# Performance work log

Hardware: AMD Instinct MI355X
Metric: run time of the kernel (lower is better)

The kernel has to match this reference:

```python
"""One inference step of a 2-layer chunk-causal streaming encoder (interleaved Conformer-conv / sliding-window-GQA-with-sinks layers, each with a parallel 4-head memory cross-attention group), run for two request groups that share every weight.

Inputs
  x_prompt     (BATCH, SEQ, D_MODEL)       first SEQ frames of BATCH new streams (positions 0..SEQ-1)
  x_sample     (DEC_BATCH, DEC_SEQ, D_MODEL) next frames of DEC_BATCH running streams (positions PAST_LEN..)
  state_conv   (N_CONV_LAYERS, DEC_BATCH, CONV_WIDTH-1, CONV_CH)   last 30 depthwise-conv input rows
  cache_swa_k  (N_ATTN_LAYERS, DEC_BATCH, WINDOW, N_KV, HEAD_DIM)  newest WINDOW rotated key rows
  cache_swa_v  (N_ATTN_LAYERS, DEC_BATCH, WINDOW, N_KV, HEAD_DIM)  newest WINDOW value rows
  cache_mem_k  (DEPTH, DEC_BATCH, N_MEM, N_XH, XHEAD_DIM)          per-layer memory keys
  cache_mem_v  (DEPTH, DEC_BATCH, N_MEM, N_XH, XHEAD_DIM)          per-layer memory values
  mem_prompt   (BATCH, N_MEM, D_MODEL)     memory tokens of the prompt group
  weights: norm_g, w_in_conv, conv_w, conv_b, ln_g, ln_b, w_in_attn, sinks, w_mem_kv, w_out, final_g

Output tuple
  y_prompt            (BATCH, SEQ, D_MODEL)
  y_sample            (DEC_BATCH, DEC_SEQ, D_MODEL)
  new_conv_prompt     (N_CONV_LAYERS, BATCH, CONV_WIDTH-1, CONV_CH)
  new_conv_sample     (N_CONV_LAYERS, DEC_BATCH, CONV_WIDTH-1, CONV_CH)
  new_swa_k_prompt    (N_ATTN_LAYERS, BATCH, WINDOW, N_KV, HEAD_DIM)
  new_swa_v_prompt    (N_ATTN_LAYERS, BATCH, WINDOW, N_KV, HEAD_DIM)
  new_swa_k_sample    (N_ATTN_LAYERS, DEC_BATCH, WINDOW, N_KV, HEAD_DIM)
  new_swa_v_sample    (N_ATTN_LAYERS, DEC_BATCH, WINDOW, N_KV, HEAD_DIM)
  new_mem_k_prompt    (DEPTH, BATCH, N_MEM, N_XH, XHEAD_DIM)
  new_mem_v_prompt    (DEPTH, BATCH, N_MEM, N_XH, XHEAD_DIM)
"""
import math
import jax, jax.numpy as jnp
from jax import lax

D_MODEL = 1024
BATCH = 2
SEQ = 16384
DEPTH = 2
DEC_BATCH = 16
DEC_SEQ = 64
PAST_LEN = 2048

CHUNK = 64
N_MEM = 256
CONV_CH = D_MODEL
CONV_WIDTH = 31
N_Q = 16
N_KV = 2
HEAD_DIM = 64
G = N_Q // N_KV
WINDOW = 128
WIN_CHUNKS = WINDOW // CHUNK
ROPE_THETA = 10000.0
N_XH = 4
XHEAD_DIM = 128
X_WIDTH = N_XH * XHEAD_DIM
N_CONV_LAYERS = (DEPTH + 1) // 2
N_ATTN_LAYERS = DEPTH // 2
ATTN_Q = N_Q * HEAD_DIM
ATTN_KV = N_KV * HEAD_DIM
CONV_IN = 3 * CONV_CH + 2 * X_WIDTH
ATTN_IN = 2 * ATTN_Q + 2 * ATTN_KV + 2 * X_WIDTH
BRANCH_W = CONV_CH + X_WIDTH
RMS_EPS = 1e-6
LN_EPS = 1e-5


def rms_norm(x, g):
    xf = x.astype(jnp.float32)
    y = xf * lax.rsqrt(jnp.mean(xf * xf, axis=-1, keepdims=True) + RMS_EPS)
    return (y * g.astype(jnp.float32)).astype(x.dtype)


def layer_norm(x, g, b):
    xf = x.astype(jnp.float32)
    mu = jnp.mean(xf, axis=-1, keepdims=True)
    xc = xf - mu
    y = xc * lax.rsqrt(jnp.mean(xc * xc, axis=-1, keepdims=True) + LN_EPS)
    return (y * g.astype(jnp.float32) + b.astype(jnp.float32)).astype(x.dtype)


def rope(x, pos):
    half = HEAD_DIM // 2
    inv = ROPE_THETA ** (-jnp.arange(half, dtype=jnp.float32) / half)
    ang = pos.astype(jnp.float32)[:, None] * inv[None, :]
    cos = jnp.cos(ang)[:, None, :]
    sin = jnp.sin(ang)[:, None, :]
    xf = x.astype(jnp.float32)
    x1, x2 = xf[..., :half], xf[..., half:]
    return jnp.concatenate([x1 * cos - x2 * sin, x2 * cos + x1 * sin], axis=-1).astype(x.dtype)


def sink_softmax(s, sink):
    sink = jnp.broadcast_to(sink.astype(jnp.float32), s.shape[:-1] + (1,))
    return jax.nn.softmax(jnp.concatenate([s, sink], axis=-1), axis=-1)[..., :-1]


def swa_banded(q, k, v, sinks):
    B, S = q.shape[:2]
    nc = S // CHUNK
    pad = WIN_CHUNKS * CHUNK
    L = (WIN_CHUNKS + 1) * CHUNK
    kp = jnp.pad(k, ((0, 0), (pad, 0), (0, 0), (0, 0))).reshape(B, nc + WIN_CHUNKS, CHUNK, N_KV, HEAD_DIM)
    vp = jnp.pad(v, ((0, 0), (pad, 0), (0, 0), (0, 0))).reshape(B, nc + WIN_CHUNKS, CHUNK, N_KV, HEAD_DIM)
    kb = jnp.concatenate([kp[:, j:j + nc] for j in range(WIN_CHUNKS + 1)], axis=2)
    vb = jnp.concatenate([vp[:, j:j + nc] for j in range(WIN_CHUNKS + 1)], axis=2)
    qb = q.reshape(B, nc, CHUNK, N_KV, G, HEAD_DIM)
    s = jnp.einsum('bcqkgd,bcjkd->bckgqj', qb, kb).astype(jnp.float32) * (1.0 / math.sqrt(HEAD_DIM))
    key_chunk = jnp.arange(nc)[:, None] - WIN_CHUNKS + jnp.arange(L)[None, :] // CHUNK
    valid = (key_chunk >= 0)[None, :, None, None, None, :]
    s = jnp.where(valid, s, -jnp.inf)
    p = sink_softmax(s, sinks.reshape(1, 1, N_KV, G, 1, 1))
    o = jnp.einsum('bckgqj,bcjkd->bcqkgd', p.astype(vb.dtype), vb)
    return o.reshape(B, S, ATTN_Q)


def swa_with_past(q, kk, vv, sinks):
    B, T = q.shape[:2]
    qb = q.reshape(B, T, N_KV, G, HEAD_DIM)
    s = jnp.einsum('btkgd,bjkd->bkgtj', qb, kk).astype(jnp.float32) * (1.0 / math.sqrt(HEAD_DIM))
    p = sink_softmax(s, sinks.reshape(1, N_KV, G, 1, 1))
    o = jnp.einsum('bkgtj,bjkd->btkgd', p.astype(vv.dtype), vv)
    return o.reshape(B, T, ATTN_Q)


def depthwise_causal(u_ext, w, b):
    out = lax.conv_general_dilated(u_ext, w[:, None, :].astype(u_ext.dtype), window_strides=(1,),
                                   padding='VALID', dimension_numbers=('NWC', 'WIO', 'NWC'),
                                   feature_group_count=CONV_CH)
    return out + b.astype(out.dtype)


def mem_cross_attn(q, mk, mv):
    B, T = q.shape[:2]
    s = jnp.einsum('bthd,bmhd->bhtm', q, mk).astype(jnp.float32) * (1.0 / math.sqrt(XHEAD_DIM))
    p = jax.nn.softmax(s, axis=-1)
    o = jnp.einsum('bhtm,bmhd->bthd', p.astype(mv.dtype), mv)
    return o.reshape(B, T, X_WIDTH)


def trunk(x, pos, mem_k, mem_v, conv_hist, swa_k_hist, swa_v_hist,
          norm_g, w_in_conv, conv_w, conv_b, ln_g, ln_b, w_in_attn, sinks, w_out, final_g):
    B, T = x.shape[:2]
    new_conv, new_k, new_v = [], [], []
    for i in range(DEPTH):
        j = i // 2
        h = rms_norm(x, norm_g[i])
        if i % 2 == 0:
            p = h @ w_in_conv[j]
            a, bg, z, xq, xz = jnp.split(p, [CONV_CH, 2 * CONV_CH, 3 * CONV_CH, 3 * CONV_CH + X_WIDTH], axis=-1)
            u = a * jax.nn.sigmoid(bg)
            hist = jnp.zeros((B, CONV_WIDTH - 1, CONV_CH), u.dtype) if conv_hist is None else conv_hist[j].astype(u.dtype)
            u_ext = jnp.concatenate([hist, u], axis=1)
            c = depthwise_causal(u_ext, conv_w[j], conv_b[j])
            mix = jax.nn.silu(layer_norm(c, ln_g[j], ln_b[j])) * jax.nn.silu(z)
            new_conv.append(u_ext[:, -(CONV_WIDTH - 1):])
        else:
            p = h @ w_in_attn[j]
            q, k, v, z, xq, xz = jnp.split(
                p, [ATTN_Q, ATTN_Q + ATTN_KV, ATTN_Q + 2 * ATTN_KV, 2 * ATTN_Q + 2 * ATTN_KV,
                    2 * ATTN_Q + 2 * ATTN_KV + X_WIDTH], axis=-1)
            q = rope(q.reshape(B, T, N_Q, HEAD_DIM), pos)
            k = rope(k.reshape(B, T, N_KV, HEAD_DIM), pos)
            v = v.reshape(B, T, N_KV, HEAD_DIM)
            if swa_k_hist is None:
                o = swa_banded(q, k, v, sinks[j])
                new_k.append(k[:, -WINDOW:])
                new_v.append(v[:, -WINDOW:])
            else:
                kk = jnp.concatenate([swa_k_hist[j].astype(k.dtype), k], axis=1)
                vv = jnp.concatenate([swa_v_hist[j].astype(v.dtype), v], axis=1)
                o = swa_with_past(q, kk, vv, sinks[j])
                new_k.append(kk[:, -WINDOW:])
                new_v.append(vv[:, -WINDOW:])
            mix = o * jax.nn.silu(z)
        xo = mem_cross_attn(xq.reshape(B, T, N_XH, XHEAD_DIM), mem_k[i].astype(xq.dtype),
                            mem_v[i].astype(xq.dtype)) * jax.nn.silu(xz)
        x = x + jnp.concatenate([mix, xo], axis=-1) @ w_out[i]
    return rms_norm(x, final_g), jnp.stack(new_conv), jnp.stack(new_k), jnp.stack(new_v)


def setup_inputs(seed: int = 0) -> dict:
    key = jax.random.key(seed)
    ks = jax.random.split(key, 20)
    f32 = jnp.float32

    def nrm(k, shape, s):
        return jax.random.normal(k, shape, f32) * s

    return {
        'x_prompt': nrm(ks[0], (BATCH, SEQ, D_MODEL), 1.0),
        'x_sample': nrm(ks[1], (DEC_BATCH, DEC_SEQ, D_MODEL), 1.0),
        'state_conv': nrm(ks[2], (N_CONV_LAYERS, DEC_BATCH, CONV_WIDTH - 1, CONV_CH), 0.5),
        'cache_swa_k': nrm(ks[3], (N_ATTN_LAYERS, DEC_BATCH, WINDOW, N_KV, HEAD_DIM), 1.0),
        'cache_swa_v': nrm(ks[4], (N_ATTN_LAYERS, DEC_BATCH, WINDOW, N_KV, HEAD_DIM), 1.0),
        'cache_mem_k': nrm(ks[5], (DEPTH, DEC_BATCH, N_MEM, N_XH, XHEAD_DIM), 1.0),
        'cache_mem_v': nrm(ks[6], (DEPTH, DEC_BATCH, N_MEM, N_XH, XHEAD_DIM), 1.0),
        'mem_prompt': nrm(ks[7], (BATCH, N_MEM, D_MODEL), 1.0),
        'norm_g': 1.0 + nrm(ks[8], (DEPTH, D_MODEL), 0.02),
        'w_in_conv': nrm(ks[9], (N_CONV_LAYERS, D_MODEL, CONV_IN), D_MODEL ** -0.5),
        'conv_w': nrm(ks[10], (N_CONV_LAYERS, CONV_WIDTH, CONV_CH), CONV_WIDTH ** -0.5),
        'conv_b': nrm(ks[11], (N_CONV_LAYERS, CONV_CH), 0.01),
        'ln_g': 1.0 + nrm(ks[12], (N_CONV_LAYERS, CONV_CH), 0.02),
        'ln_b': nrm(ks[13], (N_CONV_LAYERS, CONV_CH), 0.01),
        'w_in_attn': nrm(ks[14], (N_ATTN_LAYERS, D_MODEL, ATTN_IN), D_MODEL ** -0.5),
        'sinks': nrm(ks[15], (N_ATTN_LAYERS, N_Q), 1.0),
        'w_mem_kv': nrm(ks[16], (DEPTH, D_MODEL, 2 * X_WIDTH), D_MODEL ** -0.5),
        'w_out': nrm(ks[17], (DEPTH, BRANCH_W, D_MODEL), BRANCH_W ** -0.5),
        'final_g': 1.0 + nrm(ks[18], (D_MODEL,), 0.02),
    }


def reference(x_prompt, x_sample, state_conv, cache_swa_k, cache_swa_v, cache_mem_k, cache_mem_v,
              mem_prompt, norm_g, w_in_conv, conv_w, conv_b, ln_g, ln_b, w_in_attn, sinks,
              w_mem_kv, w_out, final_g):
    kv = jnp.einsum('bmd,lde->lbme', mem_prompt, w_mem_kv)
    mem_k_p = kv[..., :X_WIDTH].reshape(DEPTH, BATCH, N_MEM, N_XH, XHEAD_DIM)
    mem_v_p = kv[..., X_WIDTH:].reshape(DEPTH, BATCH, N_MEM, N_XH, XHEAD_DIM)

    pos_p = jnp.arange(x_prompt.shape[1], dtype=jnp.int32)
    y_prompt, conv_p, k_p, v_p = trunk(x_prompt, pos_p, mem_k_p, mem_v_p, None, None, None,
                                       norm_g, w_in_conv, conv_w, conv_b, ln_g, ln_b, w_in_attn,
                                       sinks, w_out, final_g)

    pos_s = PAST_LEN + jnp.arange(x_sample.shape[1], dtype=jnp.int32)
    y_sample, conv_s, k_s, v_s = trunk(x_sample, pos_s, cache_mem_k, cache_mem_v, state_conv,
                                       cache_swa_k, cache_swa_v,
                                       norm_g, w_in_conv, conv_w, conv_b, ln_g, ln_b, w_in_attn,
                                       sinks, w_out, final_g)
    return (y_prompt, y_sample, conv_p, conv_s, k_p, v_p, k_s, v_s, mem_k_p, mem_v_p)
```

## Files before the change

### kernel.hip

```cpp
#include <hip/hip_runtime.h>
#include <hip/hip_cooperative_groups.h>
#include <cstdio>
#include <cstdint>
namespace cg = cooperative_groups;
namespace pg8 {
#define PG8_LAS __attribute__((address_space(3)))
typedef unsigned short bf16_t;
typedef short bf16x8 __attribute__((ext_vector_type(8)));
typedef float f32x4 __attribute__((ext_vector_type(4)));
typedef unsigned u32x4 __attribute__((ext_vector_type(4)));
constexpr int BM = 256, BK = 64, HALF = 128, HTB = HALF * BK * 2  , STAGE_BYTES = 8 * HTB, NXCD = 8, WGM = 8;

__host__ __device__ __forceinline__ int lds_byte(int r, int c) { const int st = (r >> 4) * 2 + (c >> 5), rr = r & 15, cc = c & 31, ob = rr * 64 + cc * 2; return st * 1024 + (ob ^ (((ob >> 9) & 1) << 5)); }
__host__ __device__ __forceinline__ void stage_rc(int b, int& R, int& C) { const int st = b / 1024, sb = b % 1024, swz = sb ^ (((sb >> 9) & 1) << 5); R = (st >> 1) * 16 + swz / 64; C = (st & 1) * 32 + (swz % 64) / 2; }
__host__ __device__ __forceinline__ int perm32(int rho) { const int n = rho >> 4, i = rho & 15; return 8 * (i >> 2) + 4 * n + (i & 3); }

struct Unit { int pm, pn, ko, ix; };
struct Gemm { const bf16_t* A; const bf16_t* Bt; int M, N, K, ld; };

struct StaticOrder {
    int nM, nN, nwg, G, c;
    __host__ __device__ void init(int M, int N, int G_, int c_) { nM = M / BM; nN = N / BM; nwg = nM * nN; G = G_; c = c_; }
    __host__ __device__ bool next(int i, Unit& u) const {
        const long L = (long)i * G + c; if (L >= nwg) return false;
// ... 117 lines not shown
    if constexpr (Epi::AFTER_DRAIN) { E.fused(acc, cur, wr, wc, fr, fq, lds, wid, lane); S.done(cur); }
#undef PG8_SA
#undef PG8_SB
#undef PG8_STAGE
#undef PG8_LDA
#undef PG8_LDB
#undef PG8_MMA
#undef PG8_WAIT_V
#undef PG8_WAIT_L
#undef PG8_BAR
#undef PG8_SCHED
}
}


#define LAS __attribute__((address_space(3)))
#define DI __device__ __forceinline__
using pg8::bf16_t; using pg8::bf16x8; using pg8::f32x4; using pg8::u32x4;
typedef short s16x4 __attribute__((ext_vector_type(4)));
typedef float f32x16 __attribute__((ext_vector_type(16)));
typedef float f32x2 __attribute__((ext_vector_type(2)));
typedef unsigned u32x2 __attribute__((ext_vector_type(2)));
typedef __bf16 bf16x2_t __attribute__((ext_vector_type(2)));

constexpr int TP = 32768, TSMP = 1024, TT = TP + TSMP;
constexpr int DM = 1024;
constexpr int NTHR = 512;
constexpr float LOG2E = 1.4426950408889634f;
constexpr float QSCALE = 0.125f * LOG2E;
constexpr float XSCALE = 0.08838834764831845f * LOG2E;
constexpr size_t MiB = 1u << 20;
constexpr size_t WS_PART = 416 * MiB;
constexpr size_t WS_CTL = 31 * MiB, CTL_BYTES = 65536;
constexpr size_t WS_PS = 28 * MiB;
constexpr size_t WS_WC = 0, WS_WA = 8 * MiB, WS_WO = 15 * MiB, WS_WM = 21 * MiB, WS_MP = 25 * MiB, WS_MK = 26 * MiB, WS_MV = 27 * MiB;
constexpr size_t WS_H = 32 * MiB, WS_U = 98 * MiB, WS_Z = 164 * MiB, WS_XQ = 230 * MiB, WS_XZ = 263 * MiB, WS_A2 = 296 * MiB, WS_K = 395 * MiB, WS_V = 404 * MiB, WS_END = 432 * MiB;
constexpr size_t O_Y = 0, O_CONVP = 34603008, O_CONVS = 34664448, O_KP = 35155968, O_VP = 35188736, O_KS = 35221504, O_VS = 35483648, O_MKP = 35745792, O_MVP = 36270080, O_TOTAL = 36794368;
constexpr int LDS_BYTES = 147456;

struct Args {
    const float* in[19]; float* out; unsigned char* ws; int ph_lo, ph_hi;
};

DI unsigned pk2(float lo, float hi) { f32x2 v = {lo, hi}; bf16x2_t b = __builtin_convertvector(v, bf16x2_t); return __builtin_bit_cast(unsigned, b); }
DI float bflo(unsigned u) { return __uint_as_float(u << 16); }
DI float bfhi(unsigned u) { return __uint_as_float(u & 0xffff0000u); }
DI float sigmoidf_(float x) { return __builtin_amdgcn_rcpf(1.0f + __expf(-x)); }
DI float siluf_(float x) { return x * sigmoidf_(x); }
DI u32x4 pack8(f32x4 a, f32x4 b) { u32x4 w; w.x = pk2(a[0], a[1]); w.y = pk2(a[2], a[3]); w.z = pk2(b[0], b[1]); w.w = pk2(b[2], b[3]); return w; }
DI u32x4 pack8f(const float* s) { f32x4 a = *(const f32x4*)s, b = *(const f32x4*)(s + 4); return pack8(a, b); }
DI float wave_sum(float v) {
#pragma unroll
    for (int o = 1; o < 64; o <<= 1) v += __shfl_xor(v, o);
    return v;
}

#define ROWLOOP _Pragma("unroll") for (int ai = 0; ai < 2; ++ai) _Pragma("unroll") for (int m = 0; m < 4; ++m)
#define ROWDEF const int row = row0 + ai * 128 + m * 16;
#define RSRDEF float rsr; if (rs_lds) rsr = rs_lds[u.ix * 256 + (row & 255)]; else { const f32x4* pp = (const f32x4*)(PS + (size_t)row * 16); const f32x4 p0 = pp[0], p1 = pp[1], p2 = pp[2], p3 = pp[3]; \
    const float ssum = ((p0[0] + p0[1]) + (p0[2] + p0[3])) + ((p1[0] + p1[1]) + (p1[2] + p1[3])) + ((p2[0] + p2[1]) + (p2[2] + p2[3])) + ((p3[0] + p3[1]) + (p3[2] + p3[3])); \
    rsr = 1.0f / sqrtf(ssum * (1.f / DM) + 1e-6f); }

struct Epi1 {
    static constexpr bool PERM = true, AFTER_DRAIN = false;
    bf16_t *U, *ZS, *XQ, *XZ; float* out;
    DI void operator()(const f32x4 (&acc)[2][2][4][2], const pg8::Unit& u, int wr, int wc, int fr, int fq) const {
        const int row0 = u.pm * 256 + wr * 64 + fr; const int pn = u.pn; const int cw = wc * 32 + 8 * fq;
        if (pn < 8) {
            const int ch0 = pn * 128 + cw;
            ROWLOOP { ROWDEF
                f32x4 u0, u1;
#pragma unroll
                for (int j = 0; j < 4; ++j) { u0[j] = acc[ai][0][m][0][j] * sigmoidf_(acc[ai][1][m][0][j]); u1[j] = acc[ai][0][m][1][j] * sigmoidf_(acc[ai][1][m][1][j]); }
                *(u32x4*)(U + (size_t)row * DM + ch0) = pack8(u0, u1);
                float* cp = nullptr;
                if (row < TP) { const int t = row & 16383; if (t >= 16354) cp = out + O_CONVP + ((size_t)((row >> 14) * 30 + (t - 16354))) * DM + ch0; }
                else { const int r2 = row - TP, t = r2 & 63; if (t >= 34) cp = out + O_CONVS + ((size_t)((r2 >> 6) * 30 + (t - 34))) * DM + ch0; }
                if (cp) { *(f32x4*)cp = u0; *(f32x4*)(cp + 4) = u1; }
             }
        } else if (pn < 12) {
#pragma unroll
            for (int bj = 0; bj < 2; ++bj) { const int col = (pn - 8) * 256 + bj * 128 + cw;
                ROWLOOP { ROWDEF  f32x4 a = acc[ai][bj][m][0], b = acc[ai][bj][m][1];
#pragma unroll
                    for (int j = 0; j < 4; ++j) { a[j] = siluf_(a[j]); b[j] = siluf_(b[j]); }
                    *(u32x4*)(ZS + (size_t)row * DM + col) = pack8(a, b);  } }
        } else if (pn < 14) {
#pragma unroll
            for (int bj = 0; bj < 2; ++bj) { const int col = (pn - 12) * 256 + bj * 128 + cw;
                ROWLOOP { ROWDEF  *(u32x4*)(XQ + (size_t)row * 512 + col) = pack8(acc[ai][bj][m][0] * XSCALE, acc[ai][bj][m][1] * XSCALE);  } }
        } else {
#pragma unroll
            for (int bj = 0; bj < 2; ++bj) { const int col = (pn - 14) * 256 + bj * 128 + cw;
                ROWLOOP { ROWDEF  f32x4 a = acc[ai][bj][m][0], b = acc[ai][bj][m][1];
#pragma unroll
                    for (int j = 0; j < 4; ++j) { a[j] = siluf_(a[j]); b[j] = siluf_(b[j]); }
                    *(u32x4*)(XZ + (size_t)row * 512 + col) = pack8(a, b);  } }
        }
    }
};

struct Epi3 {
    static constexpr bool PERM = true, AFTER_DRAIN = false;
    bf16_t *Q, *KB, *VB, *ZS, *XQ, *XZ; float* out; const float* PS; const LAS float* rs_lds;
    DI void operator()(const f32x4 (&acc)[2][2][4][2], const pg8::Unit& u, int wr, int wc, int fr, int fq) const {
        const int row0 = u.pm * 256 + wr * 64 + fr; const int pn = u.pn; const int cw = wc * 32 + 8 * fq;
        if (pn < 5) {
            const int d1 = 16 * (wc & 1) + 4 * fq;
            float invrev[4];
#pragma unroll
            for (int j = 0; j < 4; ++j) invrev[j] = __builtin_amdgcn_exp2f(-(float)(d1 + j) * 0.41524101186092033f) * 0.15915494309189535f;
            ROWLOOP { ROWDEF RSRDEF
                const int pos = row < TP ? (row & 16383) : 2048 + ((row - TP) & 63);
                float cs[4], sn[4];
#pragma unroll
                for (int j = 0; j < 4; ++j) { const float rr = __builtin_amdgcn_fractf((float)pos * invrev[j]); cs[j] = __builtin_amdgcn_cosf(rr); sn[j] = __builtin_amdgcn_sinf(rr); }
                if (pn < 4) {
#pragma unroll
                    for (int bj = 0; bj < 2; ++bj) { const int head = pn * 4 + bj * 2 + (wc >> 1);
                        f32x4 x1 = (acc[ai][bj][m][0] * rsr), x2 = (acc[ai][bj][m][1] * rsr), o1, o2;
#pragma unroll
                        for (int j = 0; j < 4; ++j) { o1[j] = (x1[j] * cs[j] - x2[j] * sn[j]) * QSCALE; o2[j] = (x2[j] * cs[j] + x1[j] * sn[j]) * QSCALE; }
                        bf16_t* qp = Q + (size_t)row * DM + head * 64 + d1;
                        u32x2 w1, w2; w1.x = pk2(o1[0], o1[1]); w1.y = pk2(o1[2], o1[3]); w2.x = pk2(o2[0], o2[1]); w2.y = pk2(o2[2], o2[3]);
                        *(u32x2*)qp = w1; *(u32x2*)(qp + 32) = w2; }
                } else {
                    float* kc = nullptr; float* vc = nullptr;
// ... 12 lines not shown
                        if (vc) { *(f32x4*)(vc + cw) = a; *(f32x4*)(vc + cw + 4) = b; } }
                }
             }
        } else if (pn < 9) {
            ROWLOOP { ROWDEF RSRDEF
#pragma unroll
                for (int bj = 0; bj < 2; ++bj) { const int col = (pn - 5) * 256 + bj * 128 + cw;
                    f32x4 a = (acc[ai][bj][m][0] * rsr), b = (acc[ai][bj][m][1] * rsr);
#pragma unroll
                    for (int j = 0; j < 4; ++j) { a[j] = siluf_(a[j]); b[j] = siluf_(b[j]); }
                    *(u32x4*)(ZS + (size_t)row * DM + col) = pack8(a, b); } }
        } else if (pn < 11) {
            ROWLOOP { ROWDEF RSRDEF
#pragma unroll
                for (int bj = 0; bj < 2; ++bj) { const int col = (pn - 9) * 256 + bj * 128 + cw;
                    *(u32x4*)(XQ + (size_t)row * 512 + col) = pack8((acc[ai][bj][m][0] * rsr) * XSCALE, (acc[ai][bj][m][1] * rsr) * XSCALE); } }
        } else {
            ROWLOOP { ROWDEF RSRDEF
#pragma unroll
                for (int bj = 0; bj < 2; ++bj) { const int col = (pn - 11) * 256 + bj * 128 + cw;
                    f32x4 a = (acc[ai][bj][m][0] * rsr), b = (acc[ai][bj][m][1] * rsr);
#pragma unroll
                    for (int j = 0; j < 4; ++j) { a[j] = siluf_(a[j]); b[j] = siluf_(b[j]); }
                    *(u32x4*)(XZ + (size_t)row * 512 + col) = pack8(a, b); } }
        }
    }
};

struct Epi2 {
    static constexpr bool PERM = true, AFTER_DRAIN = false;
    const bf16_t* XB; bf16_t* X2;
    DI void operator()(const f32x4 (&acc)[2][2][4][2], const pg8::Unit& u, int wr, int wc, int fr, int fq) const {
        const int row0 = u.pm * 256 + wr * 64 + fr; const int cw = u.pn * 256 + wc * 32 + 8 * fq;
#pragma unroll
        for (int ai = 0; ai < 2; ++ai) {
            u32x4 res[4][2];
#pragma unroll
            for (int m = 0; m < 4; ++m)
#pragma unroll
                for (int bj = 0; bj < 2; ++bj) res[m][bj] = *(const u32x4*)(XB + (size_t)(row0 + ai * 128 + m * 16) * DM + cw + bj * 128);
            asm volatile("" ::: "memory");
#pragma unroll
            for (int m = 0; m < 4; ++m)
#pragma unroll
                for (int bj = 0; bj < 2; ++bj) { const u32x4 r = res[m][bj];
                    const f32x4 v0 = (f32x4){bflo(r.x), bfhi(r.x), bflo(r.y), bfhi(r.y)} + acc[ai][bj][m][0], v1 = (f32x4){bflo(r.z), bfhi(r.z), bflo(r.w), bfhi(r.w)} + acc[ai][bj][m][1];
                    *(u32x4*)(X2 + (size_t)(row0 + ai * 128 + m * 16) * DM + cw + bj * 128) = pack8(v0, v1); }
            asm volatile("" ::: "memory");
        }
    }
};

struct SplitOrder {
    int c;
    __device__ bool next(int i, pg8::Unit& u) const { if (i > 0 || c >= 64) return false; u.pm = 128 + (c >> 4); u.pn = (c >> 2) & 3; u.ko = (c & 3) * 384; u.ix = 0; return true; }
    DI void a_ready(const pg8::Unit&) const {}
    DI void done(const pg8::Unit&) const {}
};
struct OneTile {
    int pm, pn;
    __device__ bool next(int i, pg8::Unit& u) const { if (i > 0) return false; u.pm = pm; u.pn = pn; u.ko = 0; u.ix = 0; return true; }
    DI void a_ready(const pg8::Unit&) const {}
    DI void done(const pg8::Unit&) const {}
};
struct Order3 {
    int G, c;
    __device__ bool next(int i, pg8::Unit& u) const {
        const int L = i * G + c; if (L >= 1536) return false;
        const int wgid = (L & 7) * 192 + (L >> 3);
        if (wgid < 1248) { const int gid = wgid / 104, w = wgid % 104; u.pm = gid * 8 + (w & 7); u.pn = w >> 3; }
        else { const int w2 = wgid - 1248, gid = w2 / 72, w = w2 % 72; u.pm = 96 + gid * 8 + (w & 7); u.pn = w >> 3; }
        u.ko = 0; u.ix = i; return true;
    }
    DI void a_ready(const pg8::Unit&) const {}
    DI void done(const pg8::Unit&) const {}
};
struct EpiPart {
    static constexpr bool PERM = true, AFTER_DRAIN = false;
    float* part;
    DI void operator()(const f32x4 (&acc)[2][2][4][2], const pg8::Unit& u, int wr, int wc, int fr, int fq) const {
        const int row0 = (u.pm - 128) * 256 + wr * 64 + fr; const int cw = u.pn * 256 + wc * 32 + 8 * fq;
        float* base = part + (size_t)(u.ko / 384) * (TSMP * DM);
        ROWLOOP { ROWDEF
            float* dst = base + (size_t)row * DM;
#pragma unroll
            for (int bj = 0; bj < 2; ++bj) { *(f32x4*)(dst + cw + bj * 128) = acc[ai][bj][m][0]; *(f32x4*)(dst + cw + bj * 128 + 4) = acc[ai][bj][m][1]; }
        }
    }
};
struct Epi2a {
    static constexpr bool PERM = true, AFTER_DRAIN = false;
    const float* xp; bf16_t* XB; float* PS;
    DI void operator()(const f32x4 (&acc)[2][2][4][2], const pg8::Unit& u, int wr, int wc, int fr, int fq) const {
        const int row0 = u.pm * 256 + wr * 64 + fr; const int cw = u.pn * 256 + wc * 32 + 8 * fq;
#pragma unroll
        for (int ai = 0; ai < 2; ++ai) {
            f32x4 res[4][2][2];
#pragma unroll
            for (int m = 0; m < 4; ++m) { const float* src = xp + (size_t)(row0 + ai * 128 + m * 16) * DM + cw;
#pragma unroll
                for (int bj = 0; bj < 2; ++bj) { res[m][bj][0] = *(const f32x4*)(src + bj * 128); res[m][bj][1] = *(const f32x4*)(src + bj * 128 + 4); } }
            asm volatile("" ::: "memory");
#pragma unroll
            for (int m = 0; m < 4; ++m) { const int row = row0 + ai * 128 + m * 16;
                bf16_t* xb = XB + (size_t)row * DM;
                float ss = 0.f;
#pragma unroll
                for (int bj = 0; bj < 2; ++bj) { const int col = cw + bj * 128;
                    const f32x4 v0 = res[m][bj][0] + acc[ai][bj][m][0], v1 = res[m][bj][1] + acc[ai][bj][m][1];
                    *(u32x4*)(xb + col) = pack8(v0, v1);
                    ss += (v0[0] * v0[0] + v0[1] * v0[1]) + (v0[2] * v0[2] + v0[3] * v0[3]) + (v1[0] * v1[0] + v1[1] * v1[1]) + (v1[2] * v1[2] + v1[3] * v1[3]); }
                ss += __shfl_xor(ss, 16); ss += __shfl_xor(ss, 32);
                if (fq == 0) PS[(size_t)row * 16 + u.pn * 4 + wc] = ss;
            }
            asm volatile("" ::: "memory");
        }
    }
};
struct EpiM {
    static constexpr bool PERM = true, AFTER_DRAIN = false;
    bf16_t *MK, *MV; float* out;
    DI void operator()(const f32x4 (&acc)[2][2][4][2], const pg8::Unit& u, int wr, int wc, int fr, int fq) const {
        const int row0 = u.pm * 256 + wr * 64 + fr;
#pragma unroll
        for (int bj = 0; bj < 2; ++bj) { const int c = u.pn * 256 + bj * 128 + wc * 32 + 8 * fq; const int layer = c >> 10, e = c & 1023, isv = e >> 9, e2 = e & 511;
            ROWLOOP { ROWDEF  const size_t o = ((size_t)((layer * 2 + (row >> 8)) * 256 + (row & 255))) * 512 + e2;
                float* fo = out + (isv ? O_MVP : O_MKP) + o; bf16_t* bo = (isv ? MV : MK) + o;
                *(f32x4*)fo = acc[ai][bj][m][0]; *(f32x4*)(fo + 4) = acc[ai][bj][m][1];
                *(u32x4*)bo = pack8(acc[ai][bj][m][0], acc[ai][bj][m][1]);  } }
    }
};

DI int map_conv(int n) { if (n < 2048) { const int ch = n & 1023; return ((ch >> 7) << 8) + ((n >> 10) << 7) + (ch & 127); } return n; }
DI int ropepos(int d) { return 32 * ((d & 31) >> 4) + 8 * ((d >> 2) & 3) + 4 * (d >> 5) + (d & 3); }
DI int map_attn(int n) { if (n < 1152) return (n & ~63) + ropepos(n & 63); return n; }
template <int MAP> DI void transpose_item(const float* W, int K, int N, bf16_t* WT, LAS float* scr, int item, int lane, const float* gain = nullptr) {
    const int nblk = N / 32, kb = item / nblk, nb = item % nblk, k0 = 64 * kb, n0 = 32 * nb;
    float tv[32];
#pragma unroll
    for (int i = 0; i < 32; ++i) tv[i] = W[(size_t)(k0 + 2 * i + (lane >> 5)) * N + n0 + (lane & 31)];
#pragma unroll
    for (int i = 0; i < 32; ++i) scr[(2 * i + (lane >> 5)) * 33 + (lane & 31)] = tv[i];
    asm volatile("s_waitcnt lgkmcnt(0)" ::: "memory");
    const int c = lane & 7;
#pragma unroll
    for (int j = 0; j < 4; ++j) { const int n = (lane >> 3) + 8 * j; const LAS float* s = scr + (8 * c) * 33 + n;
        f32x4 g0 = {1.f, 1.f, 1.f, 1.f}, g1 = g0; if (gain) { g0 = *(const f32x4*)(gain + k0 + 8 * c); g1 = *(const f32x4*)(gain + k0 + 8 * c + 4); }
        u32x4 o; o.x = pk2(s[0 * 33] * g0[0], s[1 * 33] * g0[1]); o.y = pk2(s[2 * 33] * g0[2], s[3 * 33] * g0[3]); o.z = pk2(s[4 * 33] * g1[0], s[5 * 33] * g1[1]); o.w = pk2(s[6 * 33] * g1[2], s[7 * 33] * g1[3]);
        const int nn = n0 + n; const int dr = MAP == 1 ? map_conv(nn) : (MAP == 2 ? map_attn(nn) : nn);
        *(u32x4*)(WT + (size_t)dr * K + k0 + 8 * c) = o; }
    asm volatile("s_waitcnt lgkmcnt(0)" ::: "memory");
}
DI void rms_row_bf16(const float* xrow, const float* g, bf16_t* orow, int lane) {
    const f32x4* xr = (const f32x4*)xrow + lane; const f32x4* gr = (const f32x4*)g + lane;
    f32x4 v[4]; float s = 0.f;
#pragma unroll
    for (int j = 0; j < 4; ++j) { v[j] = xr[64 * j]; s += (v[j].x * v[j].x + v[j].y * v[j].y) + (v[j].z * v[j].z + v[j].w * v[j].w); }
    const float rstd = 1.0f / sqrtf(wave_sum(s) * (1.f / DM) + 1e-6f);
    u32x2* o8 = (u32x2*)orow + lane;
#pragma unroll
    for (int j = 0; j < 4; ++j) { const f32x4 gg = gr[64 * j]; u32x2 w; w.x = pk2(v[j].x * rstd * gg.x, v[j].y * rstd * gg.y); w.y = pk2(v[j].z * rstd * gg.z, v[j].w * rstd * gg.w); o8[64 * j] = w; }
}
DI void rms_row_final(const bf16_t* xrow, float* orow, const float* g, int lane, const float* part) {
    const u32x2* xr = (const u32x2*)xrow + lane; const f32x4* gr = (const f32x4*)g + lane; f32x4* o4 = (f32x4*)orow + lane;
    f32x4 v[4]; float s = 0.f;
#pragma unroll
    for (int j = 0; j < 4; ++j) { const u32x2 r = xr[64 * j]; v[j] = (f32x4){bflo(r.x), bfhi(r.x), bflo(r.y), bfhi(r.y)};
        if (part) {
#pragma unroll
            for (int ks = 0; ks < 4; ++ks) v[j] += ((const f32x4*)(part + (size_t)ks * TSMP * DM) + lane)[64 * j]; }
        s += (v[j].x * v[j].x + v[j].y * v[j].y) + (v[j].z * v[j].z + v[j].w * v[j].w); }
    const float rstd = 1.0f / sqrtf(wave_sum(s) * (1.f / DM) + 1e-6f);
#pragma unroll
    for (int j = 0; j < 4; ++j) { const f32x4 gg = gr[64 * j]; o4[64 * j] = v[j] * rstd * gg; }
}

template <int R> DI void rms_rows_bf16(const float* xp, const float* xs, int m0, int stride, const float* g, bf16_t* H, int lane) {
    f32x4 v[R][4];
#pragma unroll
    for (int k = 0; k < R; ++k) { const int mm = m0 + k * stride; const f32x4* xr = (const f32x4*)(mm < TP ? xp + (size_t)mm * DM : xs + (size_t)(mm - TP) * DM) + lane;
#pragma unroll
        for (int j = 0; j < 4; ++j) v[k][j] = xr[64 * j]; }
    f32x4 gg[4];
#pragma unroll
    for (int j = 0; j < 4; ++j) gg[j] = ((const f32x4*)g + lane)[64 * j];
#pragma unroll
    for (int k = 0; k < R; ++k) { float s = 0.f;
#pragma unroll
        for (int j = 0; j < 4; ++j) s += (v[k][j].x * v[k][j].x + v[k][j].y * v[k][j].y) + (v[k][j].z * v[k][j].z + v[k][j].w * v[k][j].w);
        const float rstd = 1.0f / sqrtf(wave_sum(s) * (1.f / DM) + 1e-6f);
        u32x2* o8 = (u32x2*)(H + (size_t)(m0 + k * stride) * DM) + lane;
#pragma unroll
        for (int j = 0; j < 4; ++j) { u32x2 w; w.x = pk2(v[k][j].x * rstd * gg[j].x, v[k][j].y * rstd * gg[j].y); w.y = pk2(v[k][j].z * rstd * gg[j].z, v[k][j].w * rstd * gg[j].w); o8[64 * j] = w; } }
}
template <int R> DI void rms_rows_final(const bf16_t* X2, float* out, int m0, int stride, const float* g, int lane) {
    u32x2 rr[R][4];
#pragma unroll
    for (int k = 0; k < R; ++k) { const u32x2* xr = (const u32x2*)(X2 + (size_t)(m0 + k * stride) * DM) + lane;
#pragma unroll
        for (int j = 0; j < 4; ++j) rr[k][j] = xr[64 * j]; }
    f32x4 gg[4];
#pragma unroll
    for (int j = 0; j < 4; ++j) gg[j] = ((const f32x4*)g + lane)[64 * j];
#pragma unroll
    for (int k = 0; k < R; ++k) { f32x4 v[4]; float s = 0.f;
#pragma unroll
        for (int j = 0; j < 4; ++j) { v[j] = (f32x4){bflo(rr[k][j].x), bfhi(rr[k][j].x), bflo(rr[k][j].y), bfhi(rr[k][j].y)}; s += (v[j].x * v[j].x + v[j].y * v[j].y) + (v[j].z * v[j].z + v[j].w * v[j].w); }
        const float rstd = 1.0f / sqrtf(wave_sum(s) * (1.f / DM) + 1e-6f);
        f32x4* o4 = (f32x4*)(out + (size_t)(m0 + k * stride) * DM) + lane;
#pragma unroll
        for (int j = 0; j < 4; ++j) o4[64 * j] = v[j] * rstd * gg[j]; }
}

DI void prologue(const Args& a, LAS unsigned char* lds, int G) {
    const int tid = threadIdx.x, lane = tid & 63, wave = __builtin_amdgcn_readfirstlane(tid >> 6);
    LAS float* scr = (LAS float*)(lds + wave * 16384);
    const int gw = blockIdx.x * 8 + wave, NGW = G * 8;
    unsigned char* ws = a.ws;
    constexpr int I_C = 16 * 128, I_A = 16 * 104, I_O = 24 * 32, I_M = 16 * 32;
    constexpr int NITEMS = I_C + I_A + 2 * I_O + 2 * I_M;
    for (int it = gw; it < NITEMS; it += NGW) {
        int r = it;
        if (r < I_C) { transpose_item<1>(a.in[9], 1024, 4096, (bf16_t*)(ws + WS_WC), scr, r, lane); continue; } r -= I_C;
        if (r < I_A) { transpose_item<2>(a.in[14], 1024, 3328, (bf16_t*)(ws + WS_WA), scr, r, lane, a.in[8] + DM); continue; } r -= I_A;
        if (r < 2 * I_O) { const int l = r / I_O; transpose_item<0>(a.in[17] + (size_t)l * 1536 * 1024, 1536, 1024, (bf16_t*)(ws + WS_WO) + (size_t)l * 1024 * 1536, scr, r % I_O, lane); continue; } r -= 2 * I_O;
        { const int l = r / I_M; transpose_item<0>(a.in[16] + (size_t)l * 1024 * 1024, 1024, 1024, (bf16_t*)(ws + WS_WM) + (size_t)l * 1024 * 1024, scr, r % I_M, lane); }
    }
    bf16_t* H = (bf16_t*)(ws + WS_H);
    { int m = gw;
      for (; m + 3 * NGW < TT; m += 4 * NGW) rms_rows_bf16<4>(a.in[0], a.in[1], m, NGW, a.in[8], H, lane);
      for (; m < TT; m += NGW) rms_rows_bf16<1>(a.in[0], a.in[1], m, NGW, a.in[8], H, lane); }
    const int gt = blockIdx.x * NTHR + tid, NGT = G * NTHR;
    { bf16_t* MP = (bf16_t*)(ws + WS_MP); for (int i = gt; i < 512 * 1024 / 8; i += NGT) *(u32x4*)(MP + (size_t)i * 8) = pack8f(a.in[7] + (size_t)i * 8); }
    for (int i = gt; i < 2 * 16 * 2048; i += NGT) { const int which = i >> 15, r = i & 32767, b = r >> 11, o = r & 2047;
        const f32x4 v = *(const f32x4*)(a.in[3 + which] + (size_t)(b * 128 + 64) * 128 + o * 4);
        *(f32x4*)(a.out + (which ? O_VS : O_KS) + (size_t)(b * 128) * 128 + o * 4) = v; }
}

#define MFMA32(a, b, c) __builtin_amdgcn_mfma_f32_32x32x16_bf16((a), (b), (c), 0, 0, 0)
typedef short v4i16_t __attribute__((ext_vector_type(4)));
DI s16x4 v_tr(const LAS unsigned char* p) { return __builtin_bit_cast(s16x4, __builtin_amdgcn_ds_read_tr16_b64_v4i16((LAS v4i16_t*)p)); }
DI int v_lane_off(int r, int h) { const int lane = r + 32 * h; return ((lane >> 4) & 1) * 32 + (lane & 3) * 8 + (4 * h + ((lane & 15) >> 2)) * 64; }
template <int NKT, int NDS, int NDT, int KSTR, int VSTR, bool SINK>
DI void attn_core(const LAS unsigned char* Kl, const LAS unsigned char* Vl, const bf16x8 (&qf)[NDS], int kt0, float sink, f32x16 (&o)[NDT], float& rl, int r, int h) {
    f32x16 s[NKT];
#pragma unroll
    for (int kt = 0; kt < NKT; ++kt) {
        if (kt >= kt0) {
#pragma unroll
            for (int i = 0; i < 16; ++i) s[kt][i] = 0.f;
#pragma unroll
            for (int ds = 0; ds < NDS; ++ds) { const bf16x8 ka = *(const LAS bf16x8*)(Kl + (kt * 32 + r) * KSTR + ds * 32 + h * 16); s[kt] = MFMA32(ka, qf[ds], s[kt]); }
        } else {
#pragma unroll
            for (int i = 0; i < 16; ++i) s[kt][i] = -INFINITY;
        }
    }
    float m = -INFINITY;
#pragma unroll
    for (int kt = 0; kt < NKT; ++kt)
#pragma unroll
        for (int i = 0; i < 16; ++i) m = fmaxf(m, s[kt][i]);
    m = fmaxf(m, __shfl_xor(m, 32));
    if (SINK) m = fmaxf(m, sink);
// ... 435 lines not shown
            else XB_SPIN(xb_ld(&bar[XB_TOPGEN]) == tg, bar);
            __builtin_amdgcn_fence(__ATOMIC_ACQUIRE, "agent");
            xb_add(&bar[XB_XGEN(b.x)], 1u);
            asm volatile("s_waitcnt vmcnt(0)" ::: "memory");
        } else {
            XB_SPIN(xb_ld(&bar[XB_XGEN(b.x)]) == gen, bar);
            __builtin_amdgcn_fence(__ATOMIC_ACQUIRE, "agent");
            asm volatile("s_waitcnt vmcnt(0)" ::: "memory");
        }
    }
    __syncthreads();
}

__global__ void __launch_bounds__(NTHR, 2) mega_fwd(Args a) {
    extern __shared__ __attribute__((aligned(16))) unsigned char lds_raw[];
    LAS unsigned char* lds = (LAS unsigned char*)lds_raw;
    cg::grid_group grid = cg::this_grid();
    const int G = gridDim.x, lo = a.ph_lo, hi = a.ph_hi;
    unsigned char* ws = a.ws;
#ifndef PH_DISABLE
#define PH_DISABLE 0
#endif
#define IN(k) (lo <= (k) && (k) < hi && !((PH_DISABLE >> (k)) & 1))
#define SEAM(k) do { if (IN(k) && IN((k) + 1)) xcd_barrier(bar); } while (0)
    { volatile LAS unsigned* st = (volatile LAS unsigned*)(lds + LDS_BYTES - 64);
      if (threadIdx.x < 2) st[threadIdx.x] = 0u;
      __syncthreads(); }
    XcdBarrier bar = xcd_barrier_post((unsigned*)(ws + WS_CTL) + (lo == 0 ? 0 : XCD_BAR_WORDS), (volatile LAS unsigned*)(lds + LDS_BYTES - 64));
    if (hi > 1000) grid.sync();
    if (IN(0)) { prologue(a, lds, G); }
    SEAM(0);
    if (IN(1)) {
        pg8::Gemm g{(const bf16_t*)(ws + WS_H), (const bf16_t*)(ws + WS_WC), TP, 4096, 1024, 1024}; pg8::StaticOrder S; S.init(TP, 4096, G, (int)blockIdx.x);
        Epi1 E{(bf16_t*)(ws + WS_U), (bf16_t*)(ws + WS_Z), (bf16_t*)(ws + WS_XQ), (bf16_t*)(ws + WS_XZ), a.out};
        pg8::gemm_phase<Epi1, pg8::StaticOrder, true, true>(lds, g, S, E);
    }
    SEAM(1);
    if (IN(2)) {
        unsigned* flag = (unsigned*)(ws + WS_CTL) + 7168;
        for (int e = blockIdx.x; e < 80; e += G) {
            if (e < 64) { pg8::Gemm g{(const bf16_t*)(ws + WS_H), (const bf16_t*)(ws + WS_WC), TT, 4096, 1024, 1024}; OneTile S{128 + (e >> 4), e & 15};
                Epi1 E{(bf16_t*)(ws + WS_U), (bf16_t*)(ws + WS_Z), (bf16_t*)(ws + WS_XQ), (bf16_t*)(ws + WS_XZ), a.out};
                pg8::gemm_phase<Epi1, OneTile, true, true>(lds, g, S, E); }
            else { pg8::Gemm g{(const bf16_t*)(ws + WS_MP), (const bf16_t*)(ws + WS_WM), 512, 2048, 1024, 1024}; OneTile S{(e - 64) >> 3, (e - 64) & 7};
                EpiM E{(bf16_t*)(ws + WS_MK), (bf16_t*)(ws + WS_MV), a.out};
                pg8::gemm_phase<EpiM, OneTile, true, true>(lds, g, S, E); }
            asm volatile("s_waitcnt vmcnt(0)" ::: "memory"); __syncthreads();
            if (threadIdx.x == 0) { __builtin_amdgcn_fence(__ATOMIC_RELEASE, "agent"); asm volatile("s_waitcnt vmcnt(0)" ::: "memory"); (void)xb_add(flag, 1u); }
        }
        { const int tid = threadIdx.x; f32x2 wk[31];
#pragma unroll
          for (int k = 0; k < 31; ++k) wk[k] = *(const f32x2*)(a.in[10] + k * DM + 2 * tid);
          const f32x2 cb = *(const f32x2*)(a.in[11] + 2 * tid), lg = *(const f32x2*)(a.in[12] + 2 * tid), lb = *(const f32x2*)(a.in[13] + 2 * tid);
          const int sfirst = G >= 96 ? G - 16 : 0;
#pragma unroll 1
          for (int pass = 0; pass < 2; ++pass) {
              if (pass == 1) {
                  if (threadIdx.x == 0) { unsigned sp = 0; while (xb_ld(flag) < 80u) { __builtin_amdgcn_s_sleep(2); if (++sp > (1u << 22)) break; }
                      __builtin_amdgcn_fence(__ATOMIC_ACQUIRE, "agent"); asm volatile("s_waitcnt vmcnt(0)" ::: "memory"); }
                  __syncthreads(); }
              const int lim = pass ? 16 : 256;
#pragma unroll 1
              for (int idx = (int)blockIdx.x - (pass ? sfirst : 0); idx >= 0 && idx < lim; idx += G)
                  conv_run(a, lds, pass != 0, pass ? idx : idx >> 7, pass ? 0 : (idx & 127) * 4, pass ? 2 : 4, wk, cb, lg, lb);
          }
        }
    }
    if (IN(3)) {
        if (G >= 96) { const int c = blockIdx.x;
            if (c < 80) memattn_unit(a, lds, 0, c);
            else for (int u = c; u < 576; u += G - 80) memattn_unit(a, lds, 0, u);
        } else for (int u = blockIdx.x; u < 576; u += G) memattn_unit(a, lds, 0, u);
    }
    SEAM(3);
    if (IN(4)) {
        { pg8::Gemm g{(const bf16_t*)(ws + WS_A2), (const bf16_t*)(ws + WS_WO), TP, 1024, 1536, 1536}; pg8::StaticOrder S; S.init(TP, 1024, G, (int)blockIdx.x);
          Epi2a E{a.in[0], (bf16_t*)(ws + WS_H), (float*)(ws + WS_PS)};
#ifndef NO_MAIN
          pg8::gemm_phase<Epi2a, pg8::StaticOrder, true, true>(lds, g, S, E);
#endif
        }
        { pg8::Gemm g{(const bf16_t*)(ws + WS_A2), (const bf16_t*)(ws + WS_WO), TT, 1024, 384, 1536}; SplitOrder S{(int)blockIdx.x};
          EpiPart E{(float*)(ws + WS_PART)};
#ifndef NO_TAIL
          pg8::gemm_phase<EpiPart, SplitOrder, true, true>(lds, g, S, E);
#endif
        }
    }
    do { if (IN(4) && IN(6)) xcd_barrier(bar); } while (0);
    if (IN(6)) {
        pg8::Gemm g{(const bf16_t*)(ws + WS_H), (const bf16_t*)(ws + WS_WA), TT, 3328, 1024, 1024}; Order3 S{G, (int)blockIdx.x};
        Epi3 E{(bf16_t*)(ws + WS_U), (bf16_t*)(ws + WS_K), (bf16_t*)(ws + WS_V), (bf16_t*)(ws + WS_Z), (bf16_t*)(ws + WS_XQ), (bf16_t*)(ws + WS_XZ), a.out, (const float*)(ws + WS_PS), G >= 192 ? (const LAS float*)(lds + 131072) : (const LAS float*)nullptr};
        {
            LAS float* rt = (LAS float*)(lds + 131072); const float* PSg = (const float*)(ws + WS_PS);
            for (int i = (int)(threadIdx.x >> 8); i < 8; i += 2) { pg8::Unit uu; if (!S.next(i, uu)) break;
                const f32x4* pp = (const f32x4*)(PSg + ((size_t)uu.pm * 256 + (threadIdx.x & 255)) * 16); const f32x4 p0 = pp[0], p1 = pp[1], p2 = pp[2], p3 = pp[3];
                const float ssum = ((p0[0] + p0[1]) + (p0[2] + p0[3])) + ((p1[0] + p1[1]) + (p1[2] + p1[3])) + ((p2[0] + p2[1]) + (p2[2] + p2[3])) + ((p3[0] + p3[1]) + (p3[2] + p3[3]));
                rt[i * 256 + (threadIdx.x & 255)] = 1.0f / sqrtf(ssum * (1.f / DM) + 1e-6f); }
            __syncthreads(); }
        pg8::gemm_phase<Epi3, Order3, true, true>(lds, g, S, E);
        {
        const int tid = threadIdx.x, lane = tid & 63, wave = __builtin_amdgcn_readfirstlane(tid >> 6);
        const int gw = blockIdx.x * 8 + wave, NGW = G * 8; bf16_t* XB = (bf16_t*)(ws + WS_H); float* PS = (float*)(ws + WS_PS);
        const float* PART = (const float*)(ws + WS_PART);
        for (int mm = TP + gw; mm < TT; mm += NGW) {
            const size_t ro = (size_t)(mm - TP) * DM;
            const f32x4* xr = (const f32x4*)(a.in[1] + ro) + lane; u32x2* o8 = (u32x2*)(XB + (size_t)mm * DM) + lane; float s = 0.f;
#pragma unroll
            for (int j = 0; j < 4; ++j) { f32x4 v = xr[64 * j];
#pragma unroll
// ... 103 lines not shown
```

Baseline: 1.064 ms.

## Defer RMSNorm scaling into GEMM epilogue and reuse bf16 residual

The pre-norm pass now writes the raw input as bf16 plus a per-row sum of squares, instead of the normalized activations. The first-layer norm gain is folded into the transposed conv input weights, and the per-row rstd is applied in the first GEMM's epilogue from an LDS table filled before the phase. The output-projection epilogue then reads the bf16 copy as its residual rather than re-reading fp32 x_prompt, which halves residual read traffic. In exchange the residual path loses precision (bf16 instead of fp32), and the extra LDS table assumes a bounded number of tiles per block.

```diff
diff --git a/kernel.hip b/kernel.hip
--- a/kernel.hip
+++ b/kernel.hip
@@ -173,6 +173,7 @@
 constexpr size_t MiB = 1u << 20;
 constexpr size_t WS_PART = 416 * MiB;
 constexpr size_t WS_CTL = 31 * MiB, CTL_BYTES = 65536;
+constexpr size_t WS_PS0 = 30 * MiB + 512 * 1024;
 constexpr size_t WS_PS = 28 * MiB;
 constexpr size_t WS_WC = 0, WS_WA = 8 * MiB, WS_WO = 15 * MiB, WS_WM = 21 * MiB, WS_MP = 25 * MiB, WS_MK = 26 * MiB, WS_MV = 27 * MiB;
 constexpr size_t WS_H = 32 * MiB, WS_U = 98 * MiB, WS_Z = 164 * MiB, WS_XQ = 230 * MiB, WS_XZ = 263 * MiB, WS_A2 = 296 * MiB, WS_K = 395 * MiB, WS_V = 404 * MiB, WS_END = 432 * MiB;
@@ -204,15 +205,15 @@
 
 struct Epi1 {
     static constexpr bool PERM = true, AFTER_DRAIN = false;
-    bf16_t *U, *ZS, *XQ, *XZ; float* out;
+    bf16_t *U, *ZS, *XQ, *XZ; float* out; const LAS float* rs0;
     DI void operator()(const f32x4 (&acc)[2][2][4][2], const pg8::Unit& u, int wr, int wc, int fr, int fq) const {
         const int row0 = u.pm * 256 + wr * 64 + fr; const int pn = u.pn; const int cw = wc * 32 + 8 * fq;
         if (pn < 8) {
             const int ch0 = pn * 128 + cw;
-            ROWLOOP { ROWDEF
+            ROWLOOP { ROWDEF const float rsr = rs0[u.ix * 256 + (row & 255)];
                 f32x4 u0, u1;
 #pragma unroll
-                for (int j = 0; j < 4; ++j) { u0[j] = acc[ai][0][m][0][j] * sigmoidf_(acc[ai][1][m][0][j]); u1[j] = acc[ai][0][m][1][j] * sigmoidf_(acc[ai][1][m][1][j]); }
+                for (int j = 0; j < 4; ++j) { u0[j] = (acc[ai][0][m][0] * rsr)[j] * sigmoidf_((acc[ai][1][m][0] * rsr)[j]); u1[j] = (acc[ai][0][m][1] * rsr)[j] * sigmoidf_((acc[ai][1][m][1] * rsr)[j]); }
                 *(u32x4*)(U + (size_t)row * DM + ch0) = pack8(u0, u1);
                 float* cp = nullptr;
                 if (row < TP) { const int t = row & 16383; if (t >= 16354) cp = out + O_CONVP + ((size_t)((row >> 14) * 30 + (t - 16354))) * DM + ch0; }
@@ -222,18 +223,18 @@
         } else if (pn < 12) {
 #pragma unroll
             for (int bj = 0; bj < 2; ++bj) { const int col = (pn - 8) * 256 + bj * 128 + cw;
-                ROWLOOP { ROWDEF  f32x4 a = acc[ai][bj][m][0], b = acc[ai][bj][m][1];
+                ROWLOOP { ROWDEF const float rsr = rs0[u.ix * 256 + (row & 255)];  f32x4 a = (acc[ai][bj][m][0] * rsr), b = (acc[ai][bj][m][1] * rsr);
 #pragma unroll
                     for (int j = 0; j < 4; ++j) { a[j] = siluf_(a[j]); b[j] = siluf_(b[j]); }
                     *(u32x4*)(ZS + (size_t)row * DM + col) = pack8(a, b);  } }
         } else if (pn < 14) {
 #pragma unroll
             for (int bj = 0; bj < 2; ++bj) { const int col = (pn - 12) * 256 + bj * 128 + cw;
-                ROWLOOP { ROWDEF  *(u32x4*)(XQ + (size_t)row * 512 + col) = pack8(acc[ai][bj][m][0] * XSCALE, acc[ai][bj][m][1] * XSCALE);  } }
+                ROWLOOP { ROWDEF const float rsr = rs0[u.ix * 256 + (row & 255)];  *(u32x4*)(XQ + (size_t)row * 512 + col) = pack8((acc[ai][bj][m][0] * rsr) * XSCALE, (acc[ai][bj][m][1] * rsr) * XSCALE);  } }
         } else {
 #pragma unroll
             for (int bj = 0; bj < 2; ++bj) { const int col = (pn - 14) * 256 + bj * 128 + cw;
-                ROWLOOP { ROWDEF  f32x4 a = acc[ai][bj][m][0], b = acc[ai][bj][m][1];
+                ROWLOOP { ROWDEF const float rsr = rs0[u.ix * 256 + (row & 255)];  f32x4 a = (acc[ai][bj][m][0] * rsr), b = (acc[ai][bj][m][1] * rsr);
 #pragma unroll
                     for (int j = 0; j < 4; ++j) { a[j] = siluf_(a[j]); b[j] = siluf_(b[j]); }
                     *(u32x4*)(XZ + (size_t)row * 512 + col) = pack8(a, b);  } }
@@ -312,21 +313,12 @@
     const bf16_t* XB; bf16_t* X2;
     DI void operator()(const f32x4 (&acc)[2][2][4][2], const pg8::Unit& u, int wr, int wc, int fr, int fq) const {
         const int row0 = u.pm * 256 + wr * 64 + fr; const int cw = u.pn * 256 + wc * 32 + 8 * fq;
-#pragma unroll
-        for (int ai = 0; ai < 2; ++ai) {
-            u32x4 res[4][2];
-#pragma unroll
-            for (int m = 0; m < 4; ++m)
-#pragma unroll
-                for (int bj = 0; bj < 2; ++bj) res[m][bj] = *(const u32x4*)(XB + (size_t)(row0 + ai * 128 + m * 16) * DM + cw + bj * 128);
-            asm volatile("" ::: "memory");
-#pragma unroll
-            for (int m = 0; m < 4; ++m)
-#pragma unroll
-                for (int bj = 0; bj < 2; ++bj) { const u32x4 r = res[m][bj];
-                    const f32x4 v0 = (f32x4){bflo(r.x), bfhi(r.x), bflo(r.y), bfhi(r.y)} + acc[ai][bj][m][0], v1 = (f32x4){bflo(r.z), bfhi(r.z), bflo(r.w), bfhi(r.w)} + acc[ai][bj][m][1];
-                    *(u32x4*)(X2 + (size_t)(row0 + ai * 128 + m * 16) * DM + cw + bj * 128) = pack8(v0, v1); }
-            asm volatile("" ::: "memory");
+        ROWLOOP { ROWDEF
+#pragma unroll
+            for (int bj = 0; bj < 2; ++bj) { const size_t o = (size_t)row * DM + cw + bj * 128;
+                const u32x4 r = *(const u32x4*)(XB + o);
+                const f32x4 v0 = (f32x4){bflo(r.x), bfhi(r.x), bflo(r.y), bfhi(r.y)} + acc[ai][bj][m][0], v1 = (f32x4){bflo(r.z), bfhi(r.z), bflo(r.w), bfhi(r.w)} + acc[ai][bj][m][1];
+                *(u32x4*)(X2 + o) = pack8(v0, v1); }
         }
     }
 };
@@ -370,30 +362,20 @@
 };
 struct Epi2a {
     static constexpr bool PERM = true, AFTER_DRAIN = false;
-    const float* xp; bf16_t* XB; float* PS;
+    bf16_t* XB; float* PS;
     DI void operator()(const f32x4 (&acc)[2][2][4][2], const pg8::Unit& u, int wr, int wc, int fr, int fq) const {
         const int row0 = u.pm * 256 + wr * 64 + fr; const int cw = u.pn * 256 + wc * 32 + 8 * fq;
-#pragma unroll
-        for (int ai = 0; ai < 2; ++ai) {
-            f32x4 res[4][2][2];
-#pragma unroll
-            for (int m = 0; m < 4; ++m) { const float* src = xp + (size_t)(row0 + ai * 128 + m * 16) * DM + cw;
-#pragma unroll
-                for (int bj = 0; bj < 2; ++bj) { res[m][bj][0] = *(const f32x4*)(src + bj * 128); res[m][bj][1] = *(const f32x4*)(src + bj * 128 + 4); } }
-            asm volatile("" ::: "memory");
-#pragma unroll
-            for (int m = 0; m < 4; ++m) { const int row = row0 + ai * 128 + m * 16;
-                bf16_t* xb = XB + (size_t)row * DM;
-                float ss = 0.f;
-#pragma unroll
-                for (int bj = 0; bj < 2; ++bj) { const int col = cw + bj * 128;
-                    const f32x4 v0 = res[m][bj][0] + acc[ai][bj][m][0], v1 = res[m][bj][1] + acc[ai][bj][m][1];
-                    *(u32x4*)(xb + col) = pack8(v0, v1);
-                    ss += (v0[0] * v0[0] + v0[1] * v0[1]) + (v0[2] * v0[2] + v0[3] * v0[3]) + (v1[0] * v1[0] + v1[1] * v1[1]) + (v1[2] * v1[2] + v1[3] * v1[3]); }
-                ss += __shfl_xor(ss, 16); ss += __shfl_xor(ss, 32);
-                if (fq == 0) PS[(size_t)row * 16 + u.pn * 4 + wc] = ss;
-            }
-            asm volatile("" ::: "memory");
+        ROWLOOP { ROWDEF
+            bf16_t* xb = XB + (size_t)row * DM;
+            float ss = 0.f;
+#pragma unroll
+            for (int bj = 0; bj < 2; ++bj) { const int col = cw + bj * 128;
+                const u32x4 r = *(const u32x4*)(xb + col);
+                const f32x4 v0 = (f32x4){bflo(r.x), bfhi(r.x), bflo(r.y), bfhi(r.y)} + acc[ai][bj][m][0], v1 = (f32x4){bflo(r.z), bfhi(r.z), bflo(r.w), bfhi(r.w)} + acc[ai][bj][m][1];
+                *(u32x4*)(xb + col) = pack8(v0, v1);
+                ss += (v0[0] * v0[0] + v0[1] * v0[1]) + (v0[2] * v0[2] + v0[3] * v0[3]) + (v1[0] * v1[0] + v1[1] * v1[1]) + (v1[2] * v1[2] + v1[3] * v1[3]); }
+            ss += __shfl_xor(ss, 16); ss += __shfl_xor(ss, 32);
+            if (fq == 0) PS[(size_t)row * 16 + u.pn * 4 + wc] = ss;
         }
     }
 };
@@ -455,23 +437,21 @@
     for (int j = 0; j < 4; ++j) { const f32x4 gg = gr[64 * j]; o4[64 * j] = v[j] * rstd * gg; }
 }
 
-template <int R> DI void rms_rows_bf16(const float* xp, const float* xs, int m0, int stride, const float* g, bf16_t* H, int lane) {
+template <int R> DI void rms_rows_bf16(const float* xp, const float* xs, int m0, int stride, float* PS0, bf16_t* H, int lane) {
     f32x4 v[R][4];
 #pragma unroll
     for (int k = 0; k < R; ++k) { const int mm = m0 + k * stride; const f32x4* xr = (const f32x4*)(mm < TP ? xp + (size_t)mm * DM : xs + (size_t)(mm - TP) * DM) + lane;
 #pragma unroll
         for (int j = 0; j < 4; ++j) v[k][j] = xr[64 * j]; }
-    f32x4 gg[4];
-#pragma unroll
-    for (int j = 0; j < 4; ++j) gg[j] = ((const f32x4*)g + lane)[64 * j];
 #pragma unroll
     for (int k = 0; k < R; ++k) { float s = 0.f;
 #pragma unroll
         for (int j = 0; j < 4; ++j) s += (v[k][j].x * v[k][j].x + v[k][j].y * v[k][j].y) + (v[k][j].z * v[k][j].z + v[k][j].w * v[k][j].w);
-        const float rstd = 1.0f / sqrtf(wave_sum(s) * (1.f / DM) + 1e-6f);
+        s = wave_sum(s);
+        if (lane == 0) PS0[m0 + k * stride] = s;
         u32x2* o8 = (u32x2*)(H + (size_t)(m0 + k * stride) * DM) + lane;
 #pragma unroll
-        for (int j = 0; j < 4; ++j) { u32x2 w; w.x = pk2(v[k][j].x * rstd * gg[j].x, v[k][j].y * rstd * gg[j].y); w.y = pk2(v[k][j].z * rstd * gg[j].z, v[k][j].w * rstd * gg[j].w); o8[64 * j] = w; } }
+        for (int j = 0; j < 4; ++j) { u32x2 w; w.x = pk2(v[k][j].x, v[k][j].y); w.y = pk2(v[k][j].z, v[k][j].w); o8[64 * j] = w; } }
 }
 template <int R> DI void rms_rows_final(const bf16_t* X2, float* out, int m0, int stride, const float* g, int lane) {
     u32x2 rr[R][4];
@@ -501,15 +481,15 @@
     constexpr int NITEMS = I_C + I_A + 2 * I_O + 2 * I_M;
     for (int it = gw; it < NITEMS; it += NGW) {
         int r = it;
-        if (r < I_C) { transpose_item<1>(a.in[9], 1024, 4096, (bf16_t*)(ws + WS_WC), scr, r, lane); continue; } r -= I_C;
+        if (r < I_C) { transpose_item<1>(a.in[9], 1024, 4096, (bf16_t*)(ws + WS_WC), scr, r, lane, a.in[8]); continue; } r -= I_C;
         if (r < I_A) { transpose_item<2>(a.in[14], 1024, 3328, (bf16_t*)(ws + WS_WA), scr, r, lane, a.in[8] + DM); continue; } r -= I_A;
         if (r < 2 * I_O) { const int l = r / I_O; transpose_item<0>(a.in[17] + (size_t)l * 1536 * 1024, 1536, 1024, (bf16_t*)(ws + WS_WO) + (size_t)l * 1024 * 1536, scr, r % I_O, lane); continue; } r -= 2 * I_O;
         { const int l = r / I_M; transpose_item<0>(a.in[16] + (size_t)l * 1024 * 1024, 1024, 1024, (bf16_t*)(ws + WS_WM) + (size_t)l * 1024 * 1024, scr, r % I_M, lane); }
     }
     bf16_t* H = (bf16_t*)(ws + WS_H);
     { int m = gw;
-      for (; m + 3 * NGW < TT; m += 4 * NGW) rms_rows_bf16<4>(a.in[0], a.in[1], m, NGW, a.in[8], H, lane);
-      for (; m < TT; m += NGW) rms_rows_bf16<1>(a.in[0], a.in[1], m, NGW, a.in[8], H, lane); }
+      for (; m + 3 * NGW < TT; m += 4 * NGW) rms_rows_bf16<4>(a.in[0], a.in[1], m, NGW, (float*)(ws + WS_PS0), H, lane);
+      for (; m < TT; m += NGW) rms_rows_bf16<1>(a.in[0], a.in[1], m, NGW, (float*)(ws + WS_PS0), H, lane); }
     const int gt = blockIdx.x * NTHR + tid, NGT = G * NTHR;
     { bf16_t* MP = (bf16_t*)(ws + WS_MP); for (int i = gt; i < 512 * 1024 / 8; i += NGT) *(u32x4*)(MP + (size_t)i * 8) = pack8f(a.in[7] + (size_t)i * 8); }
     for (int i = gt; i < 2 * 16 * 2048; i += NGT) { const int which = i >> 15, r = i & 32767, b = r >> 11, o = r & 2047;
@@ -1011,7 +991,12 @@
     SEAM(0);
     if (IN(1)) {
         pg8::Gemm g{(const bf16_t*)(ws + WS_H), (const bf16_t*)(ws + WS_WC), TP, 4096, 1024, 1024}; pg8::StaticOrder S; S.init(TP, 4096, G, (int)blockIdx.x);
-        Epi1 E{(bf16_t*)(ws + WS_U), (bf16_t*)(ws + WS_Z), (bf16_t*)(ws + WS_XQ), (bf16_t*)(ws + WS_XZ), a.out};
+        Epi1 E{(bf16_t*)(ws + WS_U), (bf16_t*)(ws + WS_Z), (bf16_t*)(ws + WS_XQ), (bf16_t*)(ws + WS_XZ), a.out, (const LAS float*)(lds + 131072)};
+        {
+            LAS float* rt = (LAS float*)(lds + 131072); const float* P0g = (const float*)(ws + WS_PS0);
+            for (int i = (int)(threadIdx.x >> 8); i < 14; i += 2) { pg8::Unit uu; if (!S.next(i, uu)) break;
+                rt[i * 256 + (threadIdx.x & 255)] = 1.0f / sqrtf(P0g[(size_t)uu.pm * 256 + (threadIdx.x & 255)] * (1.f / DM) + 1e-6f); }
+            __syncthreads(); }
         pg8::gemm_phase<Epi1, pg8::StaticOrder, true, true>(lds, g, S, E);
     }
     SEAM(1);
@@ -1019,7 +1004,10 @@
         unsigned* flag = (unsigned*)(ws + WS_CTL) + 7168;
         for (int e = blockIdx.x; e < 80; e += G) {
             if (e < 64) { pg8::Gemm g{(const bf16_t*)(ws + WS_H), (const bf16_t*)(ws + WS_WC), TT, 4096, 1024, 1024}; OneTile S{128 + (e >> 4), e & 15};
-                Epi1 E{(bf16_t*)(ws + WS_U), (bf16_t*)(ws + WS_Z), (bf16_t*)(ws + WS_XQ), (bf16_t*)(ws + WS_XZ), a.out};
+                Epi1 E{(bf16_t*)(ws + WS_U), (bf16_t*)(ws + WS_Z), (bf16_t*)(ws + WS_XQ), (bf16_t*)(ws + WS_XZ), a.out, (const LAS float*)(lds + 131072)};
+                { LAS float* rt = (LAS float*)(lds + 131072); const float* P0g = (const float*)(ws + WS_PS0);
+                  if (threadIdx.x < 256) rt[threadIdx.x] = 1.0f / sqrtf(P0g[(size_t)S.pm * 256 + threadIdx.x] * (1.f / DM) + 1e-6f);
+                  __syncthreads(); }
                 pg8::gemm_phase<Epi1, OneTile, true, true>(lds, g, S, E); }
             else { pg8::Gemm g{(const bf16_t*)(ws + WS_MP), (const bf16_t*)(ws + WS_WM), 512, 2048, 1024, 1024}; OneTile S{(e - 64) >> 3, (e - 64) & 7};
                 EpiM E{(bf16_t*)(ws + WS_MK), (bf16_t*)(ws + WS_MV), a.out};
@@ -1054,7 +1042,7 @@
     SEAM(3);
     if (IN(4)) {
         { pg8::Gemm g{(const bf16_t*)(ws + WS_A2), (const bf16_t*)(ws + WS_WO), TP, 1024, 1536, 1536}; pg8::StaticOrder S; S.init(TP, 1024, G, (int)blockIdx.x);
-          Epi2a E{a.in[0], (bf16_t*)(ws + WS_H), (float*)(ws + WS_PS)};
+          Epi2a E{(bf16_t*)(ws + WS_H), (float*)(ws + WS_PS)};
 #ifndef NO_MAIN
           pg8::gemm_phase<Epi2a, pg8::StaticOrder, true, true>(lds, g, S, E);
 #endif
```

After: 1.060 ms. Within noise of the previous version (-0.4%).
